# Kernel optimization log

Measured on AMD Instinct MI355X. Metric: run time of the kernel, lower is better.

The kernel has to match this reference:

```python
import jax, jax.numpy as jnp
from jax import lax

D_MODEL = 1024
BATCH = 4
SEQ = 4096
DEPTH = 2

MEM_LEN = 256
D_MIX = D_MODEL
HEAD_DIM = 64
SG_WIDTH = D_MIX // 2
SG_GROUPS = SG_WIDTH // HEAD_DIM
SG_CHUNK = 128
NSA_WIDTH = D_MIX - SG_WIDTH
NSA_HEADS = NSA_WIDTH // HEAD_DIM
NSA_KV_HEADS = 2
NSA_GROUP = NSA_HEADS // NSA_KV_HEADS
KV_WIDTH = NSA_KV_HEADS * HEAD_DIM
N_BRANCH = 3
CMP_BLOCK = 32
CMP_STRIDE = 16
CMP_HIDDEN = 256
SLC_BLOCK = 64
SLC_TOPK = 16
WINDOW = 512
Q_BLOCK = 128
FORCE_SCORE = 1e4
IN_COLS = 2 * SG_WIDTH + NSA_WIDTH + 6 * KV_WIDTH + NSA_HEADS * N_BRANCH
MEM_HEADS = 4
MEM_HEAD_DIM = 128
D_FF = 4 * D_MODEL
EPS = 1e-6


def rms_norm(x, g):
    xf = x.astype(jnp.float32)
    y = xf * lax.rsqrt(jnp.mean(xf * xf, axis=-1, keepdims=True) + EPS)
    return (y * g.astype(jnp.float32)).astype(x.dtype)


def layer_norm(x, g, b):
    xf = x.astype(jnp.float32)
    mu = jnp.mean(xf, axis=-1, keepdims=True)
    xc = xf - mu
    y = xc * lax.rsqrt(jnp.mean(xc * xc, axis=-1, keepdims=True) + EPS)
    return (y * g.astype(jnp.float32) + b.astype(jnp.float32)).astype(x.dtype)


def masked_softmax(s, mask):
    s = jnp.where(mask, s.astype(jnp.float32), -jnp.inf)
    m = jnp.max(s, axis=-1, keepdims=True)
    m = jnp.where(jnp.isfinite(m), m, 0.0)
    e = jnp.exp(s - m)
    d = jnp.sum(e, axis=-1, keepdims=True)
    return e / jnp.where(d > 0, d, 1.0)


def spatial_gating_unit(u, v, ln_g, ln_b, w_s, b_s):
    B, T, _ = u.shape
    v = layer_norm(v, ln_g, ln_b)
    vb = v.reshape(B, T // SG_CHUNK, SG_CHUNK, SG_GROUPS, HEAD_DIM)
    causal = jnp.tril(jnp.ones((SG_CHUNK, SG_CHUNK), dtype=bool))
    w = jnp.where(causal[None], w_s, 0)
    s = jnp.einsum('gts,bcsgd->bctgd', w, vb) + b_s.T[None, None, :, :, None]
    return u * s.reshape(B, T, SG_WIDTH)


def compress_blocks(k, pos, w1, b1, w2, b2):
    B, T, H, d = k.shape
    kc = k.reshape(B, T // CMP_STRIDE, CMP_STRIDE, H, d)
    blocks = jnp.concatenate([kc[:, :-1], kc[:, 1:]], axis=2) + pos[None, None, :, None, :]
    flat = blocks.transpose(0, 1, 3, 2, 4).reshape(B, -1, H, CMP_BLOCK * d)
    h = jax.nn.gelu(flat @ w1 + b1)
    return h @ w2 + b2


def nsa_attention(q, kv, gate_logits, q_norm_g, k_norm_g, cmp_pos, cmp_w1, cmp_b1, cmp_w2, cmp_b2):
    B, T = q.shape[:2]
    H, G, d = NSA_KV_HEADS, NSA_GROUP, HEAD_DIM
    n_cmp = T // CMP_STRIDE - 1
    n_slc = T // SLC_BLOCK
    n_sel = min(SLC_TOPK, n_slc)
    n_qb = T // Q_BLOCK
    scale = HEAD_DIM ** -0.5
    t_pos = jnp.arange(T)

    q = rms_norm(q.reshape(B, T, H, G, d), q_norm_g)
    k_cmp, v_cmp, k_slc, v_slc, k_win, v_win = [
        a.reshape(B, T, H, d) for a in jnp.split(kv, 6, axis=-1)]

    kc = rms_norm(compress_blocks(k_cmp, cmp_pos[0], cmp_w1[0], cmp_b1[0], cmp_w2[0], cmp_b2[0]), k_norm_g[0])
    vc = compress_blocks(v_cmp, cmp_pos[1], cmp_w1[1], cmp_b1[1], cmp_w2[1], cmp_b2[1])
    s_cmp = jnp.einsum('bthgd,bnhd->bhgtn', q, kc) * scale
    cmp_end = jnp.arange(n_cmp) * CMP_STRIDE + CMP_BLOCK - 1
    p_cmp = masked_softmax(s_cmp, cmp_end[None, :] <= t_pos[:, None])
    o_cmp = jnp.einsum('bhgtn,bnhd->bthgd', p_cmp.astype(vc.dtype), vc)

    cs = jnp.arange(n_cmp) * CMP_STRIDE
    ss = jnp.arange(n_slc) * SLC_BLOCK
    overlap = jnp.clip(jnp.minimum(cs[:, None] + CMP_BLOCK, ss[None, :] + SLC_BLOCK)
                       - jnp.maximum(cs[:, None], ss[None, :]), 0, None).astype(jnp.float32) / CMP_BLOCK
    imp = jnp.einsum('bhgtn,nj->bhtj', p_cmp, overlap)
    t_blk = t_pos[:, None] // SLC_BLOCK
    j = jnp.arange(n_slc)[None, :]
    forced = (j == 0) | (j == t_blk) | (j == t_blk - 1)
    imp = jnp.where(forced, FORCE_SCORE, jnp.where(j <= t_blk, imp, -FORCE_SCORE))
    _, sel = lax.top_k(imp, n_sel)

    k_slc = rms_norm(k_slc, k_norm_g[1])
    kb = k_slc.reshape(B, n_slc, SLC_BLOCK, H, d).transpose(0, 3, 1, 2, 4)
    vb = v_slc.reshape(B, n_slc, SLC_BLOCK, H, d).transpose(0, 3, 1, 2, 4)
    qb = q.reshape(B, n_qb, Q_BLOCK, H, G, d).transpose(1, 0, 2, 3, 4, 5)
    sb = sel.reshape(B, H, n_qb, Q_BLOCK, n_sel).transpose(2, 0, 1, 3, 4)
    tb = t_pos.reshape(n_qb, Q_BLOCK)
    bi = jnp.arange(B)[:, None, None, None]
    hi = jnp.arange(H)[None, :, None, None]

    def selected_block(args):
        qc, ic, tc = args
        kg = kb[bi, hi, ic].reshape(B, H, Q_BLOCK, n_sel * SLC_BLOCK, d)
        vg = vb[bi, hi, ic].reshape(B, H, Q_BLOCK, n_sel * SLC_BLOCK, d)
        key_pos = (ic[..., None] * SLC_BLOCK + jnp.arange(SLC_BLOCK)).reshape(B, H, Q_BLOCK, n_sel * SLC_BLOCK)
        mask = (key_pos <= tc[None, None, :, None])[:, :, None]
        s = jnp.einsum('bthgd,bhtmd->bhgtm', qc, kg) * scale
        p = masked_softmax(s, mask)
        return jnp.einsum('bhgtm,bhtmd->bthgd', p.astype(vg.dtype), vg)

    o_slc = lax.map(selected_block, (qb, sb, tb)).transpose(1, 0, 2, 3, 4, 5).reshape(B, T, H, G, d)

    k_win = rms_norm(k_win, k_norm_g[2])
    pad = ((0, 0), (WINDOW, 0), (0, 0), (0, 0))
    kp = jnp.pad(k_win, pad)
    vp = jnp.pad(v_win, pad)
    win_idx = jnp.arange(n_qb)[:, None] * Q_BLOCK + jnp.arange(WINDOW + Q_BLOCK)[None, :]
    kw = kp[:, win_idx]
    vw = vp[:, win_idx]
    qw = q.reshape(B, n_qb, Q_BLOCK, H, G, d)
    s_win = jnp.einsum('bcthgd,bckhd->bhgctk', qw, kw) * scale
    q_abs = tb[:, :, None]
    k_abs = (win_idx - WINDOW)[:, None, :]
    win_mask = (k_abs <= q_abs) & (k_abs > q_abs - WINDOW) & (k_abs >= 0)
    p_win = masked_softmax(s_win, win_mask)
    o_win = jnp.einsum('bhgctk,bckhd->bcthgd', p_win.astype(vw.dtype), vw).reshape(B, T, H, G, d)

    g = jax.nn.sigmoid(gate_logits.astype(jnp.float32)).reshape(B, T, H, G, N_BRANCH).astype(q.dtype)
    o = g[..., 0:1] * o_cmp + g[..., 1:2] * o_slc + g[..., 2:3] * o_win
    return o.reshape(B, T, NSA_WIDTH)


def memory_cross_attention(h, mem, kv_norm_g, w_mq, w_mkv, q_g, k_g, w_mo):
    B, T, _ = h.shape
    M = mem.shape[1]
    q = rms_norm((h @ w_mq).reshape(B, T, MEM_HEADS, MEM_HEAD_DIM), q_g)
    k, v = jnp.split(rms_norm(mem, kv_norm_g) @ w_mkv, 2, axis=-1)
    k = rms_norm(k.reshape(B, M, MEM_HEADS, MEM_HEAD_DIM), k_g)
    v = v.reshape(B, M, MEM_HEADS, MEM_HEAD_DIM)
    s = jnp.einsum('bthd,bmhd->bhtm', q, k) * MEM_HEAD_DIM ** -0.5
    p = jax.nn.softmax(s.astype(jnp.float32), axis=-1).astype(v.dtype)
    o = jnp.einsum('bhtm,bmhd->bthd', p, v).reshape(B, T, MEM_HEADS * MEM_HEAD_DIM)
    return o @ w_mo


def setup_inputs(seed: int = 0) -> dict:
    key = jax.random.key(seed)
    ks = jax.random.split(key, 32)

    def nrm(k, shape, scale):
        return jax.random.normal(k, shape, jnp.float32) * scale

    def gain(k, shape):
        return 1.0 + 0.05 * jax.random.normal(k, shape, jnp.float32)

    L = DEPTH
    return {
        'x': nrm(ks[0], (BATCH, SEQ, D_MODEL), 1.0),
        'mem': nrm(ks[1], (BATCH, MEM_LEN, D_MODEL), 1.0),
        'norm_mix_g': gain(ks[2], (L, D_MODEL)),
        'w_in': nrm(ks[3], (L, D_MODEL, IN_COLS), D_MODEL ** -0.5),
        'sg_ln_g': gain(ks[4], (L, SG_WIDTH)),
        'sg_ln_b': nrm(ks[5], (L, SG_WIDTH), 0.02),
        'sg_w': nrm(ks[6], (L, SG_GROUPS, SG_CHUNK, SG_CHUNK), SG_CHUNK ** -0.5),
        'sg_b': 1.0 + nrm(ks[7], (L, SG_GROUPS, SG_CHUNK), 0.1),
        'q_norm_g': gain(ks[8], (L, HEAD_DIM)),
        'k_norm_g': gain(ks[9], (L, N_BRANCH, HEAD_DIM)),
        'cmp_pos': nrm(ks[10], (L, 2, CMP_BLOCK, HEAD_DIM), 0.5),
        'cmp_w1': nrm(ks[11], (L, 2, CMP_BLOCK * HEAD_DIM, CMP_HIDDEN), (CMP_BLOCK * HEAD_DIM) ** -0.5),
        'cmp_b1': nrm(ks[12], (L, 2, CMP_HIDDEN), 0.02),
        'cmp_w2': nrm(ks[13], (L, 2, CMP_HIDDEN, HEAD_DIM), CMP_HIDDEN ** -0.5),
        'cmp_b2': nrm(ks[14], (L, 2, HEAD_DIM), 0.02),
        'mix_out_g': gain(ks[15], (L, 2, SG_WIDTH)),
        'w_out': nrm(ks[16], (L, D_MIX, D_MODEL), D_MIX ** -0.5),
        'norm_mem_g': gain(ks[17], (L, D_MODEL)),
        'mem_kv_norm_g': gain(ks[18], (L, D_MODEL)),
        'w_mq': nrm(ks[19], (L, D_MODEL, MEM_HEADS * MEM_HEAD_DIM), D_MODEL ** -0.5),
        'w_mkv': nrm(ks[20], (L, D_MODEL, 2 * MEM_HEADS * MEM_HEAD_DIM), D_MODEL ** -0.5),
        'mem_q_norm_g': gain(ks[21], (L, MEM_HEAD_DIM)),
        'mem_k_norm_g': gain(ks[22], (L, MEM_HEAD_DIM)),
        'w_mo': nrm(ks[23], (L, MEM_HEADS * MEM_HEAD_DIM, D_MODEL), (MEM_HEADS * MEM_HEAD_DIM) ** -0.5),
        'norm_ffn_g': gain(ks[24], (L, D_MODEL)),
        'w_ff1': nrm(ks[25], (L, D_MODEL, D_FF), D_MODEL ** -0.5),
        'w_ff2': nrm(ks[26], (L, D_FF, D_MODEL), D_FF ** -0.5),
    }


def reference(x, mem, norm_mix_g, w_in, sg_ln_g, sg_ln_b, sg_w, sg_b, q_norm_g, k_norm_g,
              cmp_pos, cmp_w1, cmp_b1, cmp_w2, cmp_b2, mix_out_g, w_out,
              norm_mem_g, mem_kv_norm_g, w_mq, w_mkv, mem_q_norm_g, mem_k_norm_g, w_mo,
              norm_ffn_g, w_ff1, w_ff2):
    splits = [SG_WIDTH, 2 * SG_WIDTH, 2 * SG_WIDTH + NSA_WIDTH,
              2 * SG_WIDTH + NSA_WIDTH + 6 * KV_WIDTH]
    for l in range(DEPTH):
        h = rms_norm(x, norm_mix_g[l])
        z = h @ w_in[l]
        u, v, q, kv, gl = jnp.split(z, splits, axis=-1)
        a = spatial_gating_unit(jax.nn.gelu(u), jax.nn.gelu(v), sg_ln_g[l], sg_ln_b[l], sg_w[l], sg_b[l])
        b = nsa_attention(q, kv, gl, q_norm_g[l], k_norm_g[l], cmp_pos[l], cmp_w1[l], cmp_b1[l],
                          cmp_w2[l], cmp_b2[l])
        mixed = jnp.concatenate([rms_norm(a, mix_out_g[l, 0]), rms_norm(b, mix_out_g[l, 1])], axis=-1)
        x = x + mixed @ w_out[l]
        x = x + memory_cross_attention(rms_norm(x, norm_mem_g[l]), mem, mem_kv_norm_g[l], w_mq[l],
                                       w_mkv[l], mem_q_norm_g[l], mem_k_norm_g[l], w_mo[l])
        h = rms_norm(x, norm_ffn_g[l])
        x = x + jnp.square(jax.nn.relu(h @ w_ff1[l])) @ w_ff2[l]
    return x
```

## Files before the change

### kernel.hip

```cpp
#include <hip/hip_runtime.h>
#include <hip/hip_cooperative_groups.h>
#include <stdint.h>
#include <math.h>

namespace pg8 {
#define PG8_LAS __attribute__((address_space(3)))
typedef unsigned short bf16_t;
typedef short bf16x8 __attribute__((ext_vector_type(8)));
typedef float f32x4 __attribute__((ext_vector_type(4)));
typedef float f32x2 __attribute__((ext_vector_type(2)));
typedef unsigned u32x4 __attribute__((ext_vector_type(4)));
typedef unsigned u32x2 __attribute__((ext_vector_type(2)));
constexpr int BM = 256, BK = 64, HALF = 128, HTB = HALF * BK * 2, STAGE_BYTES = 8 * HTB, NXCD = 8, WGM = 8;

__host__ __device__ __forceinline__ int lds_byte(int r, int c) { const int st = (r >> 4) * 2 + (c >> 5), rr = r & 15, cc = c & 31, ob = rr * 64 + cc * 2; return st * 1024 + (ob ^ (((ob >> 9) & 1) << 5)); }
__host__ __device__ __forceinline__ void stage_rc(int b, int& R, int& C) { const int st = b / 1024, sb = b % 1024, swz = sb ^ (((sb >> 9) & 1) << 5); R = (st >> 1) * 16 + swz / 64; C = (st & 1) * 32 + (swz % 64) / 2; }
__host__ __device__ __forceinline__ int perm32(int rho) { const int n = rho >> 4, i = rho & 15; return 8 * (i >> 2) + 4 * n + (i & 3); }

struct Unit { int pm, pn; };
struct Gemm { const bf16_t* A; const bf16_t* Bt; int K; int lda; int kstepA; size_t a_s0, a_s1; };
__device__ __forceinline__ Gemm make_gemm(const bf16_t* A, const bf16_t* Bt, int K) { Gemm g; g.A = A; g.Bt = Bt; g.K = K; g.lda = K; g.kstepA = BK * 2; g.a_s0 = (size_t)BM * K * 2; g.a_s1 = 2 * g.a_s0; return g; }

struct StaticOrder {
    int nM, nN, nwg, G, c;
// ... 274 lines not shown
#pragma unroll
                for (int e = 0; e < 4; ++e) { acc[e] += p * w0[e]; acc[4 + e] += p * w1[e]; } }
#pragma unroll
            for (int e = 0; e < 8; ++e) acc[e] = wave_sum(acc[e]);
            if (lane == 0) { float* dst = (float*)(wl + W_B1P) + (lk & 1) * 256 + j0;
#pragma unroll
                for (int e = 0; e < 8; ++e) dst[e] = acc[e] + a.in[I_CB1][lk * 256 + j0 + e]; }
            continue; } r -= CV_B1;
        {
            const int t = r & 127; const float* wr = a.in[I_SGW] + ((size_t)l * 1024 + r) * 128; unsigned* dst = (unsigned*)(wl + W_SG) + (size_t)r * 64 + lane; float v[2];
#pragma unroll
            for (int e = 0; e < 2; ++e) { const int p = lane * 2 + e, ks = p >> 4, hh = (p >> 3) & 1, j = p & 7, sidx = 16 * ks + 8 * (j >> 2) + 4 * hh + (j & 3); v[e] = wr[sidx <= t ? sidx : t]; v[e] = sidx <= t ? v[e] : 0.f; }
            *dst = cvt_pk_bf16(v[0], v[1]); }
    }
}
constexpr int CONV_SPLIT = CONV_ITEMS / 2;
__device__ __forceinline__ void prologue(const Args& a, LAS unsigned char* lds, int gw, int NGW, int wave, int lane) {
    LAS float* scr = (LAS float*)(lds + wave * 16384);
    unsigned char* ws = a.ws; float* ctl = (float*)(ws + WS_CTL);
    convert_layer(a, 0, 0, CONV_ITEMS, gw, NGW, scr, lane);
    { const float* x = a.in[I_X]; bf16_t* XB = (bf16_t*)(ws + WS_XB);
      for (int r = gw; r < NTOK; r += NGW) { const f32x4* xr = (const f32x4*)(x + (size_t)r * 1024) + lane; unsigned long long* xb = (unsigned long long*)(XB + (size_t)r * 1024) + lane; float s = 0.f;
#pragma unroll
          for (int j = 0; j < 4; ++j) { const f32x4 v = xr[64 * j]; s += (v[0] * v[0] + v[1] * v[1]) + (v[2] * v[2] + v[3] * v[3]); xb[64 * j] = (unsigned long long)cvt_pk_bf16(v[0], v[1]) | ((unsigned long long)cvt_pk_bf16(v[2], v[3]) << 32); }
          s = wave_sum(s); if (lane < 16) ((float*)(ws + WS_SSQP))[(size_t)r * 16 + lane] = lane == 0 ? s : 0.f; } }
    { const float* mem = a.in[I_MEM]; bf16_t* MB = (bf16_t*)(ws + WS_MEMB);
      for (int r = gw; r < 1024; r += NGW) { const f32x4* xr = (const f32x4*)(mem + (size_t)r * 1024) + lane; unsigned long long* xb = (unsigned long long*)(MB + (size_t)r * 1024) + lane; float s = 0.f;
#pragma unroll
          for (int j = 0; j < 4; ++j) { const f32x4 v = xr[64 * j]; s += (v[0] * v[0] + v[1] * v[1]) + (v[2] * v[2] + v[3] * v[3]); xb[64 * j] = (unsigned long long)cvt_pk_bf16(v[0], v[1]) | ((unsigned long long)cvt_pk_bf16(v[2], v[3]) << 32); }
          s = wave_sum(s); if (lane == 0) ctl[SSQ_MEM_OFF + r] = s; } }
}

typedef float f32x16 __attribute__((ext_vector_type(16)));
typedef short s16x4 __attribute__((ext_vector_type(4)));
typedef short v4i16_t __attribute__((ext_vector_type(4)));
// ... 104 lines not shown
        for (int h = 0; h < 2; ++h)
#pragma unroll
            for (int r = 0; r < 16; ++r) acc[h][r] *= rs * gv[h][r]; }
    const float keep = row == 255 ? 0.f : 1.f;
#pragma unroll
    for (int h = 0; h < 2; ++h)
#pragma unroll
        for (int a4 = 0; a4 < 4; ++a4) { u32x2 w; w.x = cvt_pk_bf16(acc[h][4 * a4] * keep, acc[h][4 * a4 + 1] * keep); w.y = cvt_pk_bf16(acc[h][4 * a4 + 2] * keep, acc[h][4 * a4 + 3] * keep); *(u32x2*)(OUT + (size_t)row * 64 + 32 * h + 8 * a4 + 4 * hi) = w; }
}

constexpr int SG_STAT = 0, SG_SSQ = 1024, SG_VN = 5120;
__device__ __forceinline__ void sgu_unit(LAS unsigned char* lds, int unit, const bf16_t* U, const bf16_t* Vb, const bf16_t* Wsg, const float* lng, const float* lnb, const float* sgb, bf16_t* MIX) {
    int tid_ = threadIdx.x; asm volatile("" : "+v"(tid_)); const int tid = tid_, lane = tid & 63, g = __builtin_amdgcn_readfirstlane(tid >> 6), r32 = lane & 31, hi = lane >> 5;
    const int tok0 = unit * 128;
    LAS float* STAT = (LAS float*)(lds + SG_STAT); LAS float* SSQA = (LAS float*)(lds + SG_SSQ);
    { const int tl = tid >> 2, part = tid & 3; const u32x4* p = (const u32x4*)(Vb + (size_t)(tok0 + tl) * 512 + part * 128); float s = 0.f, s2 = 0.f;
#pragma unroll 4
      for (int i = 0; i < 16; ++i) { const u32x4 w = p[i];
#pragma unroll
          for (int e = 0; e < 4; ++e) { const float a = __uint_as_float(w[e] << 16), b = __uint_as_float(w[e] & 0xffff0000u); s += a + b; s2 += a * a + b * b; } }
      s += __shfl_xor(s, 1); s += __shfl_xor(s, 2); s2 += __shfl_xor(s2, 1); s2 += __shfl_xor(s2, 2);
      if (part == 0) { const float mu = s * (1.f / 512.f); const float var = fmaxf(s2 * (1.f / 512.f) - mu * mu, 0.f); STAT[tl * 2] = mu; STAT[tl * 2 + 1] = rsqrtf(var + 1e-6f); }
      }
    __syncthreads();
    LAS unsigned char* VN = lds + SG_VN + g * 16384;
    { const int piece = lane & 7; float gg[8], bb[8];
#pragma unroll
      for (int i = 0; i < 8; ++i) { gg[i] = lng[g * 64 + piece * 8 + i]; bb[i] = lnb[g * 64 + piece * 8 + i]; }
      u32x4 wv[16];
#pragma unroll
      for (int it = 0; it < 16; ++it) wv[it] = *(const u32x4*)(Vb + (size_t)(tok0 + it * 8 + (lane >> 3)) * 512 + g * 64 + piece * 8);
#pragma unroll
      for (int it = 0; it < 16; ++it) { const int row = it * 8 + (lane >> 3); const u32x4 w = wv[it]; const float mu = STAT[row * 2], rs = STAT[row * 2 + 1]; u32x4 o;
// ... 10 lines not shown
            for (int r = 0; r < 16; ++r) acc[dh][mt][r] = 0.f;
    const LAS char* vb = (const LAS char*)VN + ((lane >> 4) & 1) * 32 + (lane & 3) * 8 + (4 * hi + ((lane & 15) >> 2)) * 64;
    const bf16_t* wrow = Wsg + ((size_t)g * 128 + r32) * 128 + 8 * hi;
    bf16x8 wf[2][4];
#pragma unroll
    for (int mt = 0; mt < 4; ++mt) wf[0][mt] = *(const bf16x8*)(wrow + (size_t)mt * 32 * 128);
#pragma unroll
    for (int ks = 0; ks < 8; ++ks) { bf16x8 vf[2];
        if (ks < 7) {
#pragma unroll
            for (int mt = 0; mt < 4; ++mt) if (ks + 1 <= 2 * mt + 1) wf[(ks + 1) & 1][mt] = *(const bf16x8*)(wrow + (size_t)mt * 32 * 128 + (ks + 1) * 16); }
#pragma unroll
        for (int dh = 0; dh < 2; ++dh) { const s16x4 lo = vtr(vb + dh * 8192 + ks * 1024), hh = vtr(vb + dh * 8192 + ks * 1024 + 512); vf[dh] = VFRAG(lo, hh); }
#pragma unroll
        for (int mt = 0; mt < 4; ++mt) { if (ks <= 2 * mt + 1) { acc[0][mt] = MFMA32(vf[0], wf[ks & 1][mt], acc[0][mt]); acc[1][mt] = MFMA32(vf[1], wf[ks & 1][mt], acc[1][mt]); } } }
#pragma unroll
    for (int mt = 0; mt < 4; ++mt) { const int t = mt * 32 + r32; const float bias = sgb[g * 128 + t]; const bf16_t* up = U + (size_t)(tok0 + t) * 512 + g * 64 + 4 * hi; float ss = 0.f;
#pragma unroll
        for (int dh = 0; dh < 2; ++dh)
#pragma unroll
            for (int a4 = 0; a4 < 4; ++a4) { const u32x2 w = *(const u32x2*)(up + dh * 32 + a4 * 8);
                const float u0 = __uint_as_float(w.x << 16), u1 = __uint_as_float(w.x & 0xffff0000u), u2 = __uint_as_float(w.y << 16), u3 = __uint_as_float(w.y & 0xffff0000u);
                float x0 = u0 * (acc[dh][mt][4 * a4] + bias), x1 = u1 * (acc[dh][mt][4 * a4 + 1] + bias), x2 = u2 * (acc[dh][mt][4 * a4 + 2] + bias), x3 = u3 * (acc[dh][mt][4 * a4 + 3] + bias);
                acc[dh][mt][4 * a4] = x0; acc[dh][mt][4 * a4 + 1] = x1; acc[dh][mt][4 * a4 + 2] = x2; acc[dh][mt][4 * a4 + 3] = x3; ss += (x0 * x0 + x1 * x1) + (x2 * x2 + x3 * x3); }
        ss += __shfl_xor(ss, 32); if (hi == 0) SSQA[g * 128 + t] = ss; }
    __syncthreads();
#pragma unroll
    for (int mt = 0; mt < 4; ++mt) { const int t = mt * 32 + r32; float sa = 0.f;
#pragma unroll
        for (int w8 = 0; w8 < 8; ++w8) sa += SSQA[w8 * 128 + t];
        const float rs = rsqrtf(sa * (1.f / 512.f) + 1e-6f); bf16_t* op = MIX + (size_t)(tok0 + t) * 1024 + g * 64 + 4 * hi;
#pragma unroll
        for (int dh = 0; dh < 2; ++dh)
#pragma unroll
            for (int a4 = 0; a4 < 4; ++a4) { u32x2 w; w.x = cvt_pk_bf16(acc[dh][mt][4 * a4] * rs, acc[dh][mt][4 * a4 + 1] * rs); w.y = cvt_pk_bf16(acc[dh][mt][4 * a4 + 2] * rs, acc[dh][mt][4 * a4 + 3] * rs); *(u32x2*)(op + dh * 32 + a4 * 8) = w; } }
    __syncthreads();
// ... 190 lines not shown
    f32x16 tot[2], oT[2];
    const int nvalid = tq >= 31 ? (tq - 31) / 16 + 1 : 0; const int ntc = (2 * qt + 1 + 63) >> 6;
    const int ckmin = nvalid > 0 ? 0 : (1 << 20), ckmax = nvalid > 0 ? nvalid - 1 : (1 << 20);
    const bf16_t* KCb = KC + (size_t)(b * 2) * 256 * 64; const bf16_t* VCb = VC + (size_t)(b * 2) * 256 * 64;
    float lc = 0.f;
#pragma unroll
    for (int r = 0; r < 16; ++r) { oT[0][r] = 0.f; oT[1][r] = 0.f; }
    if constexpr (PARTS & 1) attn_cmp(lds, KCb, VCb, ntc, qr, oT, lc, ckmin, ckmax, kvh, wave, lane, r32, hi);
    lc += __shfl_xor(lc, 32); const float inv_lc = lc > 0.f ? 1.f / lc : 0.f;
    if (hi == 0) LINV[wave * 32 + r32] = inv_lc;
    { const float c = g0 * inv_lc;
#pragma unroll
      for (int r = 0; r < 16; ++r) { tot[0][r] = oT[0][r] * c; tot[1][r] = oT[1][r] * c; oT[0][r] = 0.f; oT[1][r] = 0.f; } }
    __syncthreads();
    if constexpr (PARTS & 2) {
#pragma unroll 1
      for (int i = 0; i < 8; ++i) { const int pair = wave * 8 + i, kvp = pair >> 5, qq = pair & 31, j = lane; const int tb = (t0 + qq) >> 6; float v = 0.f;
#pragma unroll
          for (int g = 0; g < 4; ++g) v += IMPHA[((kvp * 4 + g) * 32 + qq) * 65 + j] * LINV[(kvp * 4 + g) * 32 + qq];
          const bool forced = (j == 0) || (j == tb) || (j == tb - 1); const float val = forced ? 1e4f : (j <= tb ? v : -1e4f);
          unsigned key = __float_as_uint(val); key ^= (key & 0x80000000u) ? 0xffffffffu : 0x80000000u; key = (key & ~63u) | (unsigned)(63 - j);
          unsigned prefix = 0u;
#pragma unroll
          for (int bit = 31; bit >= 0; --bit) { const unsigned tt = prefix | (1u << bit); const int cnt = __popcll(__ballot(key >= tt)); prefix = cnt >= 16 ? tt : prefix; }
          const unsigned long long m = __ballot(key >= prefix);
          if (lane == 0) { MASKL[pair * 2] = (unsigned)m; MASKL[pair * 2 + 1] = (unsigned)(m >> 32); } } }
    __syncthreads();
    const unsigned mlo = MASKL[(kvh * 32 + r32) * 2], mhi = MASKL[(kvh * 32 + r32) * 2 + 1];
    const int jmax = (t0 + 31) >> 6;
    const bf16_t* KVb = KV + (size_t)b * T * 768;
    unsigned totp[16];
#pragma unroll
    for (int i = 0; i < 8; ++i) { totp[i] = cvt_pk_bf16(tot[0][2 * i], tot[0][2 * i + 1]); totp[8 + i] = cvt_pk_bf16(tot[1][2 * i], tot[1][2 * i + 1]); }
    float ls = 0.f;
    if constexpr (PARTS & 4) attn_stream<false>(lds, KVb + 256, KVb + 384, 0, jmax + 1, qr, oT, ls, mlo, mhi, tq, kvh, wave, lane, r32, hi);
    ls += __shfl_xor(ls, 32);
    { const float c = ls > 0.f ? g1 / ls : 0.f;
#pragma unroll
      for (int i = 0; i < 8; ++i) { totp[i] = cvt_pk_bf16(__uint_as_float(totp[i] << 16) + oT[0][2 * i] * c, __uint_as_float(totp[i] & 0xffff0000u) + oT[0][2 * i + 1] * c);
                                    totp[8 + i] = cvt_pk_bf16(__uint_as_float(totp[8 + i] << 16) + oT[1][2 * i] * c, __uint_as_float(totp[8 + i] & 0xffff0000u) + oT[1][2 * i + 1] * c); }
#pragma unroll
// ... 138 lines not shown
            XB_SPIN(xb_ld(&bar[XB_XGEN(b.x)]) == gen, bar);
            __builtin_amdgcn_fence(__ATOMIC_ACQUIRE, "agent");
            asm volatile("s_waitcnt vmcnt(0)" ::: "memory");
        }
    }
    __syncthreads();
}
constexpr size_t CTL_BAR_BYTE = 704 * 1024;
constexpr size_t CTL_FLAG_BYTE = 720 * 1024;
constexpr int LDS_ST_OFF = 147456 - 64;

struct EpiCmp {
    static constexpr bool PERM = false, AFTER_DRAIN = true;
    const float* b1p; const bf16_t* w2t; const float* b2; const float* kg0; bf16_t* OUT; float* PART; unsigned* flag; unsigned epoch; int half;
    __device__ __forceinline__ void fused(f32x4 (&acc)[2][2][4][2], const pg8::Unit&, int wr, int wc, int fr, int fq, LAS unsigned char* lds, int wid, int lane) const {
        LAS float* PB = (LAS float*)lds;
        LAS unsigned char* HB = lds;
#pragma unroll
        for (int ai = 0; ai < 2; ++ai)
#pragma unroll
            for (int m = 0; m < 4; ++m) { const int row = ai * 128 + wr * 64 + m * 16 + fr;
#pragma unroll
                for (int n = 0; n < 2; ++n) *(LAS f32x4*)(PB + row * 132 + wc * 32 + n * 16 + 4 * fq) = acc[ai][1][m][n]; }
        __syncthreads();
        u32x2 hv[2][4][2];
#pragma unroll
        for (int ai = 0; ai < 2; ++ai)
#pragma unroll
            for (int m = 0; m < 4; ++m) { const int row = ai * 128 + wr * 64 + m * 16 + fr;
#pragma unroll
// ... 13 lines not shown
#pragma unroll
        for (int ks = 0; ks < 8; ++ks) { a0[ks] = *(const bf16x8*)(w2t + (size_t)r32 * 256 + half * 128 + ks * 16 + hi * 8); a1[ks] = *(const bf16x8*)(w2t + (size_t)(32 + r32) * 256 + half * 128 + ks * 16 + hi * 8);
            bf[ks] = *(const LAS bf16x8*)(HB + row * 272 + (ks * 16 + hi * 8) * 2); }
        f32x16 o2[2];
#pragma unroll
        for (int r = 0; r < 16; ++r) { o2[0][r] = 0.f; o2[1][r] = 0.f; }
#pragma unroll
        for (int ks = 0; ks < 8; ++ks) { o2[0] = MFMA32(a0[ks], bf[ks], o2[0]); o2[1] = MFMA32(a1[ks], bf[ks], o2[1]); }
        float* pp = PART + (size_t)row * 64 + 4 * hi;
        if (half == 1) {
#pragma unroll
            for (int h = 0; h < 2; ++h)
#pragma unroll
                for (int a4 = 0; a4 < 4; ++a4) *(f32x4*)(pp + 32 * h + 8 * a4) = (f32x4){o2[h][4 * a4], o2[h][4 * a4 + 1], o2[h][4 * a4 + 2], o2[h][4 * a4 + 3]};
            asm volatile("s_waitcnt vmcnt(0)" ::: "memory"); __syncthreads();
            if (threadIdx.x == 0) { __builtin_amdgcn_fence(__ATOMIC_RELEASE, "agent"); asm volatile("s_waitcnt vmcnt(0)" ::: "memory"); __hip_atomic_store(flag, epoch, __ATOMIC_RELAXED, __HIP_MEMORY_SCOPE_AGENT); }
            return; }
        if (wid == 0) { unsigned sp = 0;
            while ((unsigned)__builtin_amdgcn_readfirstlane(__hip_atomic_load(flag, __ATOMIC_RELAXED, __HIP_MEMORY_SCOPE_AGENT)) < epoch) { __builtin_amdgcn_s_sleep(2); if (++sp > (1u << 22)) break; }
            __builtin_amdgcn_fence(__ATOMIC_ACQUIRE, "agent"); asm volatile("s_waitcnt vmcnt(0)" ::: "memory"); }
        __syncthreads();
        float ss = 0.f;
#pragma unroll
        for (int h = 0; h < 2; ++h)
#pragma unroll
            for (int a4 = 0; a4 < 4; ++a4) { const f32x4 pv = *(const f32x4*)(pp + 32 * h + 8 * a4); const f32x4 bv = *(const f32x4*)(b2 + 32 * h + 8 * a4 + 4 * hi);
#pragma unroll
                for (int e = 0; e < 4; ++e) { const float v = o2[h][4 * a4 + e] + pv[e] + bv[e]; o2[h][4 * a4 + e] = v; ss += v * v; } }
        if (kg0) { ss += __shfl_xor(ss, 32); const float rs = rsqrtf(ss * (1.f / 64.f) + 1e-6f);
#pragma unroll
            for (int h = 0; h < 2; ++h)
#pragma unroll
                for (int a4 = 0; a4 < 4; ++a4) { const f32x4 gv = *(const f32x4*)(kg0 + 32 * h + 8 * a4 + 4 * hi);
#pragma unroll
// ... 4 lines not shown
#pragma unroll
            for (int a4 = 0; a4 < 4; ++a4) { u32x2 w; w.x = cvt_pk_bf16(o2[h][4 * a4] * keep, o2[h][4 * a4 + 1] * keep); w.y = cvt_pk_bf16(o2[h][4 * a4 + 2] * keep, o2[h][4 * a4 + 3] * keep); *(u32x2*)(OUT + (size_t)row * 64 + 32 * h + 8 * a4 + 4 * hi) = w; }
    }
};

template <bool PROBE>
__device__ __forceinline__ void do_phase(const int p, const int l, const Args& args, LAS unsigned char* lds, const int G, const int bx, const int NGW) {
    unsigned char* ws = args.ws; float* xout = args.out; asm volatile("" : "+s"(ws), "+s"(xout));
    int tidp = threadIdx.x; asm volatile("" : "+v"(tidp)); const int lane = tidp & 63, wave = __builtin_amdgcn_readfirstlane(tidp >> 6), gw = bx * 8 + wave; (void)lane; (void)gw; (void)NGW;
    float* ctl = (float*)(ws + WS_CTL); bf16_t* XB = (bf16_t*)(ws + WS_XB); float* ssqp = (float*)(ws + WS_SSQP);
    unsigned char* wl = ws + WS_W + l * W_LAYER;
    if (p == 0) {
        pg8::Gemm g = pg8::make_gemm(XB, (const bf16_t*)(wl + W_IN), 1024); pg8::StaticOrder S; S.init(NTOK, INP, G, bx);
        pg8::EpiInProj E{(bf16_t*)(ws + WS_U), (bf16_t*)(ws + WS_V), (bf16_t*)(ws + WS_Q), (bf16_t*)(ws + WS_KV), (float*)(ws + WS_GL), ssqp + (size_t)(l == 0 ? 0 : 3) * NTOK * 16};
        pg8::gemm_phase<pg8::EpiInProj, pg8::StaticOrder, true>(lds, g, S, E);
    } else if (p == 1) {
      for (int vb = bx; vb < 256; vb += G) {
        if (PROBE && !((MK_P1_ROLES >> (vb < 32 ? 0 : vb < 48 ? 1 : vb < 176 ? 2 : 3)) & 1)) continue;
        if (vb < 32) { const int kv = vb >> 4, pm = (vb >> 1) & 7, half = vb & 1;
            pg8::Gemm g; g.A = (const bf16_t*)(ws + WS_KV) + kv * 128; g.Bt = (const bf16_t*)(wl + W_C1 + (size_t)kv * 512 * 1024 * 2); g.K = 1024; g.lda = 16 * 768; g.kstepA = 768 * 2; g.a_s0 = 64 * 2; g.a_s1 = (size_t)T * 768 * 2;
            pg8::OneUnit S{1, {pm, half}};
            EpiCmp E{(const float*)(wl + W_B1P) + kv * 256, (const bf16_t*)(wl + W_C2) + (size_t)kv * 64 * 256, args.in[I_CB2] + l * 128 + kv * 64, kv == 0 ? args.in[I_KNG] + l * 192 : (const float*)nullptr,
                     (bf16_t*)(ws + (kv ? WS_VC : WS_KC)) + (size_t)pm * 256 * 64, (float*)(ws + WS_HID) + (size_t)(kv * 8 + pm) * 256 * 64, (unsigned*)(ws + WS_CTL + CTL_FLAG_BYTE) + (kv * 8 + pm) * 64, (unsigned)(l + 1), half};
            pg8::gemm_phase<EpiCmp, pg8::OneUnit, false>(lds, g, S, E);
        } else if (vb < 48) { const int i = vb - 32;
            pg8::Gemm g = pg8::make_gemm((const bf16_t*)(ws + WS_MEMB), (const bf16_t*)(wl + W_MKV), 1024); pg8::OneUnit S{1, {i >> 2, i & 3}};
            pg8::EpiBf16G<0> E{(bf16_t*)(ws + WS_KVM), 1024, nullptr, ctl + SSQ_MEM_OFF, 1.f / 1024.f, 1};
            pg8::gemm_phase<pg8::EpiBf16G<0>, pg8::OneUnit, true>(lds, g, S, E);
        } else if (vb < 176) {
            sgu_unit(lds, vb - 48, (const bf16_t*)(ws + WS_U), (const bf16_t*)(ws + WS_V), (const bf16_t*)(wl + W_SG), args.in[I_SGLNG] + l * 512, args.in[I_SGLNB] + l * 512, args.in[I_SGB] + l * 1024, (bf16_t*)(ws + WS_MIX));
        } else {
            for (int t = (vb - 176) * 8 + wave; t < NTOK; t += 4 * 640) tokprep4((bf16_t*)(ws + WS_Q), (bf16_t*)(ws + WS_KV), args.in[I_QNG] + l * 64, args.in[I_KNG] + l * 192, t, 640, lane);
            if (l == 0 && !PROBE) convert_layer(args, 1, 0, CONV_SPLIT, (vb - 176) * 8 + wave, 80 * 8, (LAS float*)(lds + wave * 16384), lane);
        } }
    } else if (p == 3) {
        for (int r = gw; r < 4096; r += NGW) memk_norm_item((bf16_t*)(ws + WS_KVM), args.in[I_MKG] + l * 128, r, lane);
        for (int i = bx; i < 256; i += G) { const int b = (i & 7) >> 1, idx = (i >> 3) * 2 + (i & 1);
            attn_unit<15>(lds, b, 127 - idx, (const bf16_t*)(ws + WS_Q), (const bf16_t*)(ws + WS_KV), (const bf16_t*)(ws + WS_KC), (const bf16_t*)(ws + WS_VC), (const float*)(ws + WS_GL), (bf16_t*)(ws + WS_MIX));
            attn_unit<15>(lds, b, idx, (const bf16_t*)(ws + WS_Q), (const bf16_t*)(ws + WS_KV), (const bf16_t*)(ws + WS_KC), (const bf16_t*)(ws + WS_VC), (const float*)(ws + WS_GL), (bf16_t*)(ws + WS_MIX)); }
    } else if (p == 6) {
        for (int i = bx; i < 256; i += G) { const int b = (i & 7) >> 1, rest = (i >> 3) * 2 + (i & 1);
            memattn_unit(lds, b, rest >> 4, rest & 15, (const bf16_t*)(ws + WS_QM), (const bf16_t*)(ws + WS_KVM), args.in[I_MQG] + l * 128, (bf16_t*)(ws + WS_OM)); }
    } else if (p == 4) {
        pg8::Gemm g = pg8::make_gemm((const bf16_t*)(ws + WS_MIX), (const bf16_t*)(wl + W_OUT), 1024); pg8::StaticOrder S; S.init(NTOK, 1024, G, bx);
// ... 28 lines not shown
    const int G = gridDim.x, bx = blockIdx.x, NGW = G * 8;
    volatile LAS unsigned* bar_st = (volatile LAS unsigned*)(lds + LDS_ST_OFF);
    if (threadIdx.x < 2) bar_st[threadIdx.x] = 0u;
    __syncthreads();
    XcdBarrier xbar = xcd_barrier_post((unsigned*)(args.ws + WS_CTL + CTL_BAR_BYTE), bar_st);
    if (args.ph_hi < 0) cooperative_groups::this_grid().sync();
    if (args.ph_lo == 0) { const int tid0 = threadIdx.x, wave0 = __builtin_amdgcn_readfirstlane(tid0 >> 6); for (int e_ = 0; e_ < 1 + MK_PROBE_PRO; ++e_) prologue(args, lds, bx * 8 + wave0, NGW, wave0, tid0 & 63); }
    for (int ph = args.ph_lo > 1 ? args.ph_lo : 1; ph < args.ph_hi; ++ph) {
        if ((ph - 1) % 10 == 2) continue;
        if (ph > args.ph_lo) {
            xcd_barrier(xbar); }
        do_phase<false>((ph - 1) % 10, (ph - 1) / 10, args, lds, G, bx, NGW);
    }
#if MK_PROBE_N > 0
    if (args.ph_hi == 21) {
        xcd_barrier(xbar); do_phase<true>(0, 1, args, lds, G, bx, NGW);
        xcd_barrier(xbar); do_phase<true>(1, 1, args, lds, G, bx, NGW);
        for (int e_ = 0; e_ < MK_PROBE_N; ++e_) { xcd_barrier(xbar);
#if MK_PROBE_KIND == 100
            { int tidp = threadIdx.x; asm volatile("" : "+v"(tidp)); const int w_ = __builtin_amdgcn_readfirstlane(tidp >> 6); convert_layer(args, 1, 0, CONV_ITEMS, bx * 8 + w_, NGW, (LAS float*)(lds + w_ * 16384), tidp & 63); }
#elif MK_PROBE_KIND == 33
            for (int i = bx; i < 256; i += G) { const int b = (i & 7) >> 1, idx = (i >> 3) * 2 + (i & 1); unsigned char* ws = args.ws;
                attn_unit<MK_PROBE_PARTS>(lds, b, 127 - idx, (const bf16_t*)(ws + WS_Q), (const bf16_t*)(ws + WS_KV), (const bf16_t*)(ws + WS_KC), (const bf16_t*)(ws + WS_VC), (const float*)(ws + WS_GL), (bf16_t*)(ws + WS_MIX));
                attn_unit<MK_PROBE_PARTS>(lds, b, idx, (const bf16_t*)(ws + WS_Q), (const bf16_t*)(ws + WS_KV), (const bf16_t*)(ws + WS_KC), (const bf16_t*)(ws + WS_VC), (const float*)(ws + WS_GL), (bf16_t*)(ws + WS_MIX)); }
#elif MK_PROBE_KIND != 99
            do_phase<true>(MK_PROBE_KIND, 1, args, lds, G, bx, NGW);
#endif
        }
    }
#endif
}

}

#ifndef MK_FUSED
#define MK_FUSED 1
#endif
extern "C" void kernel_launch(void* const* d_in, const int* in_sizes, int n_in, void* d_out, int out_size, void* d_ws, size_t ws_size, hipStream_t stream) {
    using namespace mk;
// ... 15 lines not shown
```

Before: 1.407 ms.

## Overlap weight conversion with in-proj, bitonic top-k, prefetch SGU loads

When the grid has 256 blocks, the prologue now converts only the first block of layer weights. The upper half of the blocks convert the rest after the layer-0 input-projection GEMM, so that conversion runs alongside other work. The 32-step radix-select for top-k block selection is replaced with a 64-lane bitonic sort using swizzle/shuffle, with the threshold read from lane 15. The SGU unit's V stats loads are fully unrolled into registers, and U loads are double-buffered across mt iterations. There are also smaller tweaks (epoch kept in an SGPR) and new probe scaffolding.

```diff
diff --git a/kernel.hip b/kernel.hip
--- a/kernel.hip
+++ b/kernel.hip
@@ -312,11 +312,11 @@
             *dst = cvt_pk_bf16(v[0], v[1]); }
     }
 }
-constexpr int CONV_SPLIT = CONV_ITEMS / 2;
+constexpr int CONV_SPLIT = 3000;
 __device__ __forceinline__ void prologue(const Args& a, LAS unsigned char* lds, int gw, int NGW, int wave, int lane) {
     LAS float* scr = (LAS float*)(lds + wave * 16384);
     unsigned char* ws = a.ws; float* ctl = (float*)(ws + WS_CTL);
-    convert_layer(a, 0, 0, CONV_ITEMS, gw, NGW, scr, lane);
+    convert_layer(a, 0, 0, NGW == 2048 ? CV_IN : CONV_ITEMS, gw, NGW, scr, lane);
     { const float* x = a.in[I_X]; bf16_t* XB = (bf16_t*)(ws + WS_XB);
       for (int r = gw; r < NTOK; r += NGW) { const f32x4* xr = (const f32x4*)(x + (size_t)r * 1024) + lane; unsigned long long* xb = (unsigned long long*)(XB + (size_t)r * 1024) + lane; float s = 0.f;
 #pragma unroll
@@ -451,9 +451,11 @@
     int tid_ = threadIdx.x; asm volatile("" : "+v"(tid_)); const int tid = tid_, lane = tid & 63, g = __builtin_amdgcn_readfirstlane(tid >> 6), r32 = lane & 31, hi = lane >> 5;
     const int tok0 = unit * 128;
     LAS float* STAT = (LAS float*)(lds + SG_STAT); LAS float* SSQA = (LAS float*)(lds + SG_SSQ);
-    { const int tl = tid >> 2, part = tid & 3; const u32x4* p = (const u32x4*)(Vb + (size_t)(tok0 + tl) * 512 + part * 128); float s = 0.f, s2 = 0.f;
-#pragma unroll 4
-      for (int i = 0; i < 16; ++i) { const u32x4 w = p[i];
+    { const int tl = tid >> 2, part = tid & 3; const u32x4* p = (const u32x4*)(Vb + (size_t)(tok0 + tl) * 512 + part * 128); float s = 0.f, s2 = 0.f; u32x4 wl_[16];
+#pragma unroll
+      for (int i = 0; i < 16; ++i) wl_[i] = p[i];
+#pragma unroll
+      for (int i = 0; i < 16; ++i) { const u32x4 w = wl_[i];
 #pragma unroll
           for (int e = 0; e < 4; ++e) { const float a = __uint_as_float(w[e] << 16), b = __uint_as_float(w[e] & 0xffff0000u); s += a + b; s2 += a * a + b * b; } }
       s += __shfl_xor(s, 1); s += __shfl_xor(s, 2); s2 += __shfl_xor(s2, 1); s2 += __shfl_xor(s2, 2);
@@ -494,12 +496,19 @@
         for (int dh = 0; dh < 2; ++dh) { const s16x4 lo = vtr(vb + dh * 8192 + ks * 1024), hh = vtr(vb + dh * 8192 + ks * 1024 + 512); vf[dh] = VFRAG(lo, hh); }
 #pragma unroll
         for (int mt = 0; mt < 4; ++mt) { if (ks <= 2 * mt + 1) { acc[0][mt] = MFMA32(vf[0], wf[ks & 1][mt], acc[0][mt]); acc[1][mt] = MFMA32(vf[1], wf[ks & 1][mt], acc[1][mt]); } } }
-#pragma unroll
-    for (int mt = 0; mt < 4; ++mt) { const int t = mt * 32 + r32; const float bias = sgb[g * 128 + t]; const bf16_t* up = U + (size_t)(tok0 + t) * 512 + g * 64 + 4 * hi; float ss = 0.f;
+    u32x2 uu[2][8];
+    { const bf16_t* up = U + (size_t)(tok0 + r32) * 512 + g * 64 + 4 * hi;
+#pragma unroll
+      for (int q = 0; q < 8; ++q) uu[0][q] = *(const u32x2*)(up + (q >> 2) * 32 + (q & 3) * 8); }
+#pragma unroll
+    for (int mt = 0; mt < 4; ++mt) { const int t = mt * 32 + r32; const float bias = sgb[g * 128 + t]; float ss = 0.f;
+        if (mt < 3) { const bf16_t* upn = U + (size_t)(tok0 + t + 32) * 512 + g * 64 + 4 * hi;
+#pragma unroll
+            for (int q = 0; q < 8; ++q) uu[(mt + 1) & 1][q] = *(const u32x2*)(upn + (q >> 2) * 32 + (q & 3) * 8); }
 #pragma unroll
         for (int dh = 0; dh < 2; ++dh)
 #pragma unroll
-            for (int a4 = 0; a4 < 4; ++a4) { const u32x2 w = *(const u32x2*)(up + dh * 32 + a4 * 8);
+            for (int a4 = 0; a4 < 4; ++a4) { const u32x2 w = uu[mt & 1][dh * 4 + a4];
                 const float u0 = __uint_as_float(w.x << 16), u1 = __uint_as_float(w.x & 0xffff0000u), u2 = __uint_as_float(w.y << 16), u3 = __uint_as_float(w.y & 0xffff0000u);
                 float x0 = u0 * (acc[dh][mt][4 * a4] + bias), x1 = u1 * (acc[dh][mt][4 * a4 + 1] + bias), x2 = u2 * (acc[dh][mt][4 * a4 + 2] + bias), x3 = u3 * (acc[dh][mt][4 * a4 + 3] + bias);
                 acc[dh][mt][4 * a4] = x0; acc[dh][mt][4 * a4 + 1] = x1; acc[dh][mt][4 * a4 + 2] = x2; acc[dh][mt][4 * a4 + 3] = x3; ss += (x0 * x0 + x1 * x1) + (x2 * x2 + x3 * x3); }
@@ -720,17 +729,26 @@
       for (int r = 0; r < 16; ++r) { tot[0][r] = oT[0][r] * c; tot[1][r] = oT[1][r] * c; oT[0][r] = 0.f; oT[1][r] = 0.f; } }
     __syncthreads();
     if constexpr (PARTS & 2) {
-#pragma unroll 1
+      unsigned key[8], srt[8];
+#pragma unroll
       for (int i = 0; i < 8; ++i) { const int pair = wave * 8 + i, kvp = pair >> 5, qq = pair & 31, j = lane; const int tb = (t0 + qq) >> 6; float v = 0.f;
 #pragma unroll
           for (int g = 0; g < 4; ++g) v += IMPHA[((kvp * 4 + g) * 32 + qq) * 65 + j] * LINV[(kvp * 4 + g) * 32 + qq];
           const bool forced = (j == 0) || (j == tb) || (j == tb - 1); const float val = forced ? 1e4f : (j <= tb ? v : -1e4f);
-          unsigned key = __float_as_uint(val); key ^= (key & 0x80000000u) ? 0xffffffffu : 0x80000000u; key = (key & ~63u) | (unsigned)(63 - j);
-          unsigned prefix = 0u;
-#pragma unroll
-          for (int bit = 31; bit >= 0; --bit) { const unsigned tt = prefix | (1u << bit); const int cnt = __popcll(__ballot(key >= tt)); prefix = cnt >= 16 ? tt : prefix; }
-          const unsigned long long m = __ballot(key >= prefix);
-          if (lane == 0) { MASKL[pair * 2] = (unsigned)m; MASKL[pair * 2 + 1] = (unsigned)(m >> 32); } } }
+          unsigned k = __float_as_uint(val); k ^= (k & 0x80000000u) ? 0xffffffffu : 0x80000000u; key[i] = (k & ~63u) | (unsigned)(63 - j); srt[i] = key[i]; }
+#define TK_STAGE(K_, J_) do { const bool keepmax_ = (((lane & (K_)) == 0) == ((lane & (J_)) == 0)); \
+        _Pragma("unroll") for (int i = 0; i < 8; ++i) { const unsigned o_ = (J_) == 32 ? (unsigned)__shfl_xor((int)srt[i], 32) : (unsigned)__builtin_amdgcn_ds_swizzle((int)srt[i], 0x1f | ((J_) << 10)); \
+            const unsigned mx_ = srt[i] > o_ ? srt[i] : o_, mn_ = srt[i] > o_ ? o_ : srt[i]; srt[i] = keepmax_ ? mx_ : mn_; } } while (0)
+      TK_STAGE(2, 1);
+      TK_STAGE(4, 2); TK_STAGE(4, 1);
+      TK_STAGE(8, 4); TK_STAGE(8, 2); TK_STAGE(8, 1);
+      TK_STAGE(16, 8); TK_STAGE(16, 4); TK_STAGE(16, 2); TK_STAGE(16, 1);
+      TK_STAGE(32, 16); TK_STAGE(32, 8); TK_STAGE(32, 4); TK_STAGE(32, 2); TK_STAGE(32, 1);
+      TK_STAGE(64, 32); TK_STAGE(64, 16); TK_STAGE(64, 8); TK_STAGE(64, 4); TK_STAGE(64, 2); TK_STAGE(64, 1);
+#undef TK_STAGE
+#pragma unroll
+      for (int i = 0; i < 8; ++i) { const unsigned thr = (unsigned)__builtin_amdgcn_readlane((int)srt[i], 15);
+          const unsigned long long m = __ballot(key[i] >= thr); if (lane == 0) { MASKL[(wave * 8 + i) * 2] = (unsigned)m; MASKL[(wave * 8 + i) * 2 + 1] = (unsigned)(m >> 32); } } }
     __syncthreads();
     const unsigned mlo = MASKL[(kvh * 32 + r32) * 2], mhi = MASKL[(kvh * 32 + r32) * 2 + 1];
     const int jmax = (t0 + 31) >> 6;
@@ -899,6 +917,7 @@
     static constexpr bool PERM = false, AFTER_DRAIN = true;
     const float* b1p; const bf16_t* w2t; const float* b2; const float* kg0; bf16_t* OUT; float* PART; unsigned* flag; unsigned epoch; int half;
     __device__ __forceinline__ void fused(f32x4 (&acc)[2][2][4][2], const pg8::Unit&, int wr, int wc, int fr, int fq, LAS unsigned char* lds, int wid, int lane) const {
+        unsigned ep = epoch; asm volatile("" : "+s"(ep));
         LAS float* PB = (LAS float*)lds;
         LAS unsigned char* HB = lds;
 #pragma unroll
@@ -942,10 +961,10 @@
 #pragma unroll
                 for (int a4 = 0; a4 < 4; ++a4) *(f32x4*)(pp + 32 * h + 8 * a4) = (f32x4){o2[h][4 * a4], o2[h][4 * a4 + 1], o2[h][4 * a4 + 2], o2[h][4 * a4 + 3]};
             asm volatile("s_waitcnt vmcnt(0)" ::: "memory"); __syncthreads();
-            if (threadIdx.x == 0) { __builtin_amdgcn_fence(__ATOMIC_RELEASE, "agent"); asm volatile("s_waitcnt vmcnt(0)" ::: "memory"); __hip_atomic_store(flag, epoch, __ATOMIC_RELAXED, __HIP_MEMORY_SCOPE_AGENT); }
+            if (threadIdx.x == 0) { __builtin_amdgcn_fence(__ATOMIC_RELEASE, "agent"); asm volatile("s_waitcnt vmcnt(0)" ::: "memory"); __hip_atomic_store(flag, ep, __ATOMIC_RELAXED, __HIP_MEMORY_SCOPE_AGENT); }
             return; }
         if (wid == 0) { unsigned sp = 0;
-            while ((unsigned)__builtin_amdgcn_readfirstlane(__hip_atomic_load(flag, __ATOMIC_RELAXED, __HIP_MEMORY_SCOPE_AGENT)) < epoch) { __builtin_amdgcn_s_sleep(2); if (++sp > (1u << 22)) break; }
+            while ((unsigned)__builtin_amdgcn_readfirstlane(__hip_atomic_load(flag, __ATOMIC_RELAXED, __HIP_MEMORY_SCOPE_AGENT)) < ep) { __builtin_amdgcn_s_sleep(2); if (++sp > (1u << 22)) break; }
             __builtin_amdgcn_fence(__ATOMIC_ACQUIRE, "agent"); asm volatile("s_waitcnt vmcnt(0)" ::: "memory"); }
         __syncthreads();
         float ss = 0.f;
@@ -980,20 +999,22 @@
         pg8::Gemm g = pg8::make_gemm(XB, (const bf16_t*)(wl + W_IN), 1024); pg8::StaticOrder S; S.init(NTOK, INP, G, bx);
         pg8::EpiInProj E{(bf16_t*)(ws + WS_U), (bf16_t*)(ws + WS_V), (bf16_t*)(ws + WS_Q), (bf16_t*)(ws + WS_KV), (float*)(ws + WS_GL), ssqp + (size_t)(l == 0 ? 0 : 3) * NTOK * 16};
         pg8::gemm_phase<pg8::EpiInProj, pg8::StaticOrder, true>(lds, g, S, E);
+        if (l == 0 && !PROBE && G == 256 && bx >= 128)
+            convert_layer(args, 0, CV_IN, CONV_ITEMS, (bx - 128) * 8 + wave, 128 * 8, (LAS float*)(lds + wave * 16384), lane);
     } else if (p == 1) {
       for (int vb = bx; vb < 256; vb += G) {
         if (PROBE && !((MK_P1_ROLES >> (vb < 32 ? 0 : vb < 48 ? 1 : vb < 176 ? 2 : 3)) & 1)) continue;
-        if (vb < 32) { const int kv = vb >> 4, pm = (vb >> 1) & 7, half = vb & 1;
+        if (vb < 32) { if constexpr (!PROBE || (MK_P1_ROLES & 1)) { const int kv = vb >> 4, pm = (vb >> 1) & 7, half = vb & 1;
             pg8::Gemm g; g.A = (const bf16_t*)(ws + WS_KV) + kv * 128; g.Bt = (const bf16_t*)(wl + W_C1 + (size_t)kv * 512 * 1024 * 2); g.K = 1024; g.lda = 16 * 768; g.kstepA = 768 * 2; g.a_s0 = 64 * 2; g.a_s1 = (size_t)T * 768 * 2;
             pg8::OneUnit S{1, {pm, half}};
             EpiCmp E{(const float*)(wl + W_B1P) + kv * 256, (const bf16_t*)(wl + W_C2) + (size_t)kv * 64 * 256, args.in[I_CB2] + l * 128 + kv * 64, kv == 0 ? args.in[I_KNG] + l * 192 : (const float*)nullptr,
                      (bf16_t*)(ws + (kv ? WS_VC : WS_KC)) + (size_t)pm * 256 * 64, (float*)(ws + WS_HID) + (size_t)(kv * 8 + pm) * 256 * 64, (unsigned*)(ws + WS_CTL + CTL_FLAG_BYTE) + (kv * 8 + pm) * 64, (unsigned)(l + 1), half};
-            pg8::gemm_phase<EpiCmp, pg8::OneUnit, false>(lds, g, S, E);
-        } else if (vb < 48) { const int i = vb - 32;
+            pg8::gemm_phase<EpiCmp, pg8::OneUnit, false>(lds, g, S, E); }
+        } else if (vb < 48) { if constexpr (!PROBE || (MK_P1_ROLES & 2)) { const int i = vb - 32;
             pg8::Gemm g = pg8::make_gemm((const bf16_t*)(ws + WS_MEMB), (const bf16_t*)(wl + W_MKV), 1024); pg8::OneUnit S{1, {i >> 2, i & 3}};
             pg8::EpiBf16G<0> E{(bf16_t*)(ws + WS_KVM), 1024, nullptr, ctl + SSQ_MEM_OFF, 1.f / 1024.f, 1};
-            pg8::gemm_phase<pg8::EpiBf16G<0>, pg8::OneUnit, true>(lds, g, S, E);
-        } else if (vb < 176) {
+            pg8::gemm_phase<pg8::EpiBf16G<0>, pg8::OneUnit, true>(lds, g, S, E); }
+        } else if (vb < 176) { if constexpr (!PROBE || (MK_P1_ROLES & 4))
             sgu_unit(lds, vb - 48, (const bf16_t*)(ws + WS_U), (const bf16_t*)(ws + WS_V), (const bf16_t*)(wl + W_SG), args.in[I_SGLNG] + l * 512, args.in[I_SGLNB] + l * 512, args.in[I_SGB] + l * 1024, (bf16_t*)(ws + WS_MIX));
         } else {
             for (int t = (vb - 176) * 8 + wave; t < NTOK; t += 4 * 640) tokprep4((bf16_t*)(ws + WS_Q), (bf16_t*)(ws + WS_KV), args.in[I_QNG] + l * 64, args.in[I_KNG] + l * 192, t, 640, lane);
@@ -1052,8 +1073,8 @@
     }
 #if MK_PROBE_N > 0
     if (args.ph_hi == 21) {
-        xcd_barrier(xbar); do_phase<true>(0, 1, args, lds, G, bx, NGW);
-        xcd_barrier(xbar); do_phase<true>(1, 1, args, lds, G, bx, NGW);
+        xcd_barrier(xbar); do_phase<false>(0, 1, args, lds, G, bx, NGW);
+        xcd_barrier(xbar); do_phase<false>(1, 1, args, lds, G, bx, NGW);
         for (int e_ = 0; e_ < MK_PROBE_N; ++e_) { xcd_barrier(xbar);
 #if MK_PROBE_KIND == 100
             { int tidp = threadIdx.x; asm volatile("" : "+v"(tidp)); const int w_ = __builtin_amdgcn_readfirstlane(tidp >> 6); convert_layer(args, 1, 0, CONV_ITEMS, bx * 8 + w_, NGW, (LAS float*)(lds + w_ * 16384), tidp & 63); }
@@ -1061,6 +1082,12 @@
             for (int i = bx; i < 256; i += G) { const int b = (i & 7) >> 1, idx = (i >> 3) * 2 + (i & 1); unsigned char* ws = args.ws;
                 attn_unit<MK_PROBE_PARTS>(lds, b, 127 - idx, (const bf16_t*)(ws + WS_Q), (const bf16_t*)(ws + WS_KV), (const bf16_t*)(ws + WS_KC), (const bf16_t*)(ws + WS_VC), (const float*)(ws + WS_GL), (bf16_t*)(ws + WS_MIX));
                 attn_unit<MK_PROBE_PARTS>(lds, b, idx, (const bf16_t*)(ws + WS_Q), (const bf16_t*)(ws + WS_KV), (const bf16_t*)(ws + WS_KC), (const bf16_t*)(ws + WS_VC), (const float*)(ws + WS_GL), (bf16_t*)(ws + WS_MIX)); }
+#elif MK_PROBE_KIND == 34
+            { unsigned char* ws = args.ws; unsigned char* wl = ws + WS_W + W_LAYER;
+              for (int vb = bx; vb < 256; vb += G) if (vb >= 48 && vb < 176) sgu_unit(lds, vb - 48, (const bf16_t*)(ws + WS_U), (const bf16_t*)(ws + WS_V), (const bf16_t*)(wl + W_SG), args.in[I_SGLNG] + 512, args.in[I_SGLNB] + 512, args.in[I_SGB] + 1024, (bf16_t*)(ws + WS_MIX)); }
+#elif MK_PROBE_KIND == 35
+            { unsigned char* ws = args.ws; int tidp = threadIdx.x; asm volatile("" : "+v"(tidp)); const int w_ = __builtin_amdgcn_readfirstlane(tidp >> 6);
+              for (int vb = bx; vb < 256; vb += G) if (vb >= 176) for (int t = (vb - 176) * 8 + w_; t < NTOK; t += 4 * 640) tokprep4((bf16_t*)(ws + WS_Q), (bf16_t*)(ws + WS_KV), args.in[I_QNG] + 64, args.in[I_KNG] + 192, t, 640, tidp & 63); }
 #elif MK_PROBE_KIND != 99
             do_phase<true>(MK_PROBE_KIND, 1, args, lds, G, bx, NGW);
 #endif
```

Result: no change. 1.393 ms (-1.0%).
